# Performance work log

Hardware: AMD Instinct MI355X
Metric: run time of the kernel (lower is better)

## Reference

```python
"""Hybrid decoder trunk: DEPTH layers, each with (1) a parallel token-mixer block (MoBA block-sparse attention || multi-head latent attention) merged by per-channel sigmoid gates, (2) cross-attention into 256 memory tokens, (3) a SwiGLU FFN. Pre-RMSNorm, plain residual adds, final RMSNorm.
Inputs: x (BATCH, SEQ, D_MODEL) f32, mem (BATCH, 256, D_MODEL) f32, positions (BATCH, SEQ) int32, per-layer stacked weights.
Output: (BATCH, SEQ, D_MODEL).
"""
import math
import jax, jax.numpy as jnp
from jax import lax
import numpy as np

D_MODEL = 1024
BATCH = 16
SEQ = 2048
DEPTH = 4

MEM_LEN = 256
EPS = 1e-6
ROPE_THETA = 10000.0
A_HEADS = D_MODEL // 128
A_HEAD_DIM = 64
A_WIDTH = A_HEADS * A_HEAD_DIM
MOBA_BLOCK = 256
MOBA_TOPK = 3
MOBA_QCHUNK = 32
B_HEADS = D_MODEL // 128
B_NOPE = 64
B_ROPE = 32
B_VDIM = 64
B_Q_LORA = 3 * D_MODEL // 8
B_KV_LORA = D_MODEL // 4
B_WIDTH = B_HEADS * B_VDIM
ATTN_QBLOCK = 128
X_HEADS = 4
X_HEAD_DIM = 128
X_WIDTH = X_HEADS * X_HEAD_DIM
D_FF = ((8 * D_MODEL // 3 + 255) // 256) * 256
IN_WIDTH = 3 * A_WIDTH + B_Q_LORA + B_KV_LORA + B_ROPE + 2 * D_MODEL


F32 = jnp.float32


def rmsnorm(t, g):
    tf = t.astype(F32)
    y = tf * lax.rsqrt(jnp.mean(tf * tf, axis=-1, keepdims=True) + EPS)
    return (y * g.astype(F32)).astype(t.dtype)


def rope(t, pos):
    dim = t.shape[-1]
    half = dim // 2
    inv = jnp.exp(-math.log(ROPE_THETA) * (2.0 / dim) * jnp.arange(half, dtype=F32))
    ang = pos.astype(F32)[:, None, :, None] * inv
    cos, sin = jnp.cos(ang), jnp.sin(ang)
    tf = t.astype(F32)
    t1, t2 = tf[..., :half], tf[..., half:]
    return jnp.concatenate([t1 * cos - t2 * sin, t2 * cos + t1 * sin], axis=-1).astype(t.dtype)


def _heads(t, n):
    b, s, _ = t.shape
    return t.reshape(b, s, n, -1).transpose(0, 2, 1, 3)


def _merge(o):
    b, h, s, d = o.shape
    return o.transpose(0, 2, 1, 3).reshape(b, s, h * d)


def moba_attention(q, k, v):
    """q, k, v: (B, H, S, d). Each query scores fully-past key blocks by q . mean(k_block),
    gathers the top min(3, #past) blocks plus attends causally inside its own block."""
    b, h, s, d = q.shape
    nb = -(-s // MOBA_BLOCK)
    pad = nb * MOBA_BLOCK - s
    kp = jnp.pad(k, ((0, 0), (0, 0), (0, pad), (0, 0)))
    vp = jnp.pad(v, ((0, 0), (0, 0), (0, pad), (0, 0)))
    kb = kp.reshape(b, h, nb, MOBA_BLOCK, d)
    vb = vp.reshape(b, h, nb, MOBA_BLOCK, d)
    kbar = jnp.mean(kb.astype(F32), axis=3)
    n_sel = min(MOBA_TOPK, nb)
    scale = d ** -0.5
    bi = jnp.arange(b)[:, None, None, None]
    hi = jnp.arange(h)[None, :, None, None]
    blk_ids = jnp.arange(nb)
    slot_ids = jnp.arange(n_sel)
    own_offsets = jnp.arange(MOBA_BLOCK)

    def chunk(c):
        start = c * MOBA_QCHUNK
        qc = lax.dynamic_slice_in_dim(q, start, MOBA_QCHUNK, axis=2)
        tq = start + jnp.arange(MOBA_QCHUNK)
        cur = start // MOBA_BLOCK
        gate = jnp.einsum('bhcd,bhnd->bhcn', qc.astype(F32), kbar)
        gate = jnp.where(blk_ids < cur, gate, -jnp.inf)
        _, sel = lax.top_k(gate, n_sel)
        ks = kb[bi, hi, sel]
        vs = vb[bi, hi, sel]
        s_sel = jnp.einsum('bhcd,bhcnkd->bhcnk', qc, ks, preferred_element_type=F32) * scale
        s_sel = jnp.where((slot_ids < cur)[:, None], s_sel, -jnp.inf)
        s_sel = s_sel.reshape(b, h, MOBA_QCHUNK, n_sel * MOBA_BLOCK)
        k_own = lax.dynamic_slice_in_dim(kp, cur * MOBA_BLOCK, MOBA_BLOCK, axis=2)
        v_own = lax.dynamic_slice_in_dim(vp, cur * MOBA_BLOCK, MOBA_BLOCK, axis=2)
        kpos = cur * MOBA_BLOCK + own_offsets
        s_own = jnp.einsum('bhcd,bhkd->bhck', qc, k_own, preferred_element_type=F32) * scale
        s_own = jnp.where(kpos[None, :] <= tq[:, None], s_own, -jnp.inf)
        p = jax.nn.softmax(jnp.concatenate([s_sel, s_own], axis=-1), axis=-1)
        p_sel = p[..., :n_sel * MOBA_BLOCK].reshape(b, h, MOBA_QCHUNK, n_sel, MOBA_BLOCK).astype(v.dtype)
        p_own = p[..., n_sel * MOBA_BLOCK:].astype(v.dtype)
        return (jnp.einsum('bhcnk,bhcnkd->bhcd', p_sel, vs)
                + jnp.einsum('bhck,bhkd->bhcd', p_own, v_own))

    out = lax.map(chunk, jnp.arange(s // MOBA_QCHUNK))
    return out.transpose(1, 2, 0, 3, 4).reshape(b, h, s, d)


def mla_attention(q_nope, q_pe, k_nope, k_pe, v):
    """Causal MLA attention swept over 128-query blocks.
    q_nope, k_nope (B, H, S, NOPE); q_pe (B, H, S, ROPE); k_pe (B, S, ROPE) shared by all heads; v (B, H, S, VDIM)."""
    b, h, s, _ = q_nope.shape
    scale = (B_NOPE + B_ROPE) ** -0.5
    kpos = jnp.arange(s)

    def blk(i):
        st = i * ATTN_QBLOCK
        qn = lax.dynamic_slice_in_dim(q_nope, st, ATTN_QBLOCK, axis=2)
        qr = lax.dynamic_slice_in_dim(q_pe, st, ATTN_QBLOCK, axis=2)
        sc = (jnp.einsum('bhqd,bhkd->bhqk', qn, k_nope, preferred_element_type=F32)
              + jnp.einsum('bhqr,bkr->bhqk', qr, k_pe, preferred_element_type=F32)) * scale
        qpos = st + jnp.arange(ATTN_QBLOCK)
        sc = jnp.where(kpos[None, :] <= qpos[:, None], sc, -jnp.inf)
        p = jax.nn.softmax(sc, axis=-1).astype(v.dtype)
        return jnp.einsum('bhqk,bhkd->bhqd', p, v)

    out = lax.map(blk, jnp.arange(s // ATTN_QBLOCK))
    return out.transpose(1, 2, 0, 3, 4).reshape(b, h, s, B_VDIM)


def parallel_mixer(h, pos, w_in, q_lat_norm, w_uq, kv_lat_norm, w_ukv, w_branch_a, w_branch_b, w_out):
    splits = list(np.cumsum([A_WIDTH, A_WIDTH, A_WIDTH, B_Q_LORA, B_KV_LORA, B_ROPE, D_MODEL]))
    qa, ka, va, q_lat, kv_lat, k_pe, g_a, g_b = jnp.split(h @ w_in, splits, axis=-1)
    o_a = moba_attention(rope(_heads(qa, A_HEADS), pos), rope(_heads(ka, A_HEADS), pos), _heads(va, A_HEADS))
    q = _heads(rmsnorm(q_lat, q_lat_norm) @ w_uq, B_HEADS)
    q_nope, q_pe = q[..., :B_NOPE], rope(q[..., B_NOPE:], pos)
    kv = _heads(rmsnorm(kv_lat, kv_lat_norm) @ w_ukv, B_HEADS)
    k_nope, v_b = kv[..., :B_NOPE], kv[..., B_NOPE:]
    k_pe = rope(k_pe[:, None], pos)[:, 0]
    o_b = mla_attention(q_nope, q_pe, k_nope, k_pe, v_b)
    merged = (jax.nn.sigmoid(g_a) * (_merge(o_a) @ w_branch_a)
              + jax.nn.sigmoid(g_b) * (_merge(o_b) @ w_branch_b))
    return merged @ w_out


def memory_cross_attention(h, m, w_xq, w_xkv, w_xo):
    q = _heads(h @ w_xq, X_HEADS)
    k, v = jnp.split(m @ w_xkv, 2, axis=-1)
    k, v = _heads(k, X_HEADS), _heads(v, X_HEADS)
    sc = jnp.einsum('bhqd,bhkd->bhqk', q, k, preferred_element_type=F32) * (X_HEAD_DIM ** -0.5)
    p = jax.nn.softmax(sc, axis=-1).astype(v.dtype)
    return _merge(jnp.einsum('bhqk,bhkd->bhqd', p, v)) @ w_xo


def swiglu(h, w_gate_up, w_down):
    gt, up = jnp.split(h @ w_gate_up, 2, axis=-1)
    return (jax.nn.silu(gt) * up) @ w_down


def setup_inputs(seed: int = 0) -> dict:
    key = jax.random.key(seed)
    ks = jax.random.split(key, 24)
    out_scale = (2 * DEPTH) ** -0.5

    def dense(k, shape, fan_in, scale=1.0):
        return jax.random.normal(k, shape, F32) * (scale * fan_in ** -0.5)

    def gain(k, shape):
        return 1.0 + 0.05 * jax.random.normal(k, shape, F32)

    L = DEPTH
    offsets = jax.random.randint(ks[2], (BATCH,), 0, 1024, dtype=jnp.int32)
    positions = offsets[:, None] + jnp.arange(SEQ, dtype=jnp.int32)[None, :]
    return {
        "x": jax.random.normal(ks[0], (BATCH, SEQ, D_MODEL), F32),
        "mem": jax.random.normal(ks[1], (BATCH, MEM_LEN, D_MODEL), F32),
        "positions": positions,
        "norm_mix": gain(ks[3], (L, D_MODEL)),
        "w_in": dense(ks[4], (L, D_MODEL, IN_WIDTH), D_MODEL),
        "q_lat_norm": gain(ks[5], (L, B_Q_LORA)),
        "w_uq": dense(ks[6], (L, B_Q_LORA, B_HEADS * (B_NOPE + B_ROPE)), B_Q_LORA),
        "kv_lat_norm": gain(ks[7], (L, B_KV_LORA)),
        "w_ukv": dense(ks[8], (L, B_KV_LORA, B_HEADS * (B_NOPE + B_VDIM)), B_KV_LORA),
        "w_branch_a": dense(ks[9], (L, A_WIDTH, D_MODEL), A_WIDTH),
        "w_branch_b": dense(ks[10], (L, B_WIDTH, D_MODEL), B_WIDTH),
        "w_out": dense(ks[11], (L, D_MODEL, D_MODEL), D_MODEL, out_scale),
        "norm_xattn": gain(ks[12], (L, D_MODEL)),
        "norm_mem": gain(ks[13], (L, D_MODEL)),
        "w_xq": dense(ks[14], (L, D_MODEL, X_WIDTH), D_MODEL),
        "w_xkv": dense(ks[15], (L, D_MODEL, 2 * X_WIDTH), D_MODEL),
        "w_xo": dense(ks[16], (L, X_WIDTH, D_MODEL), X_WIDTH, out_scale),
        "norm_ffn": gain(ks[17], (L, D_MODEL)),
        "w_gate_up": dense(ks[18], (L, D_MODEL, 2 * D_FF), D_MODEL),
        "w_down": dense(ks[19], (L, D_FF, D_MODEL), D_FF, out_scale),
        "norm_final": gain(ks[20], (D_MODEL,)),
    }


def reference(x, mem, positions, norm_mix, w_in, q_lat_norm, w_uq, kv_lat_norm, w_ukv,
              w_branch_a, w_branch_b, w_out, norm_xattn, norm_mem, w_xq, w_xkv, w_xo,
              norm_ffn, w_gate_up, w_down, norm_final):
    for l in range(DEPTH):
        x = x + parallel_mixer(rmsnorm(x, norm_mix[l]), positions, w_in[l], q_lat_norm[l], w_uq[l],
                               kv_lat_norm[l], w_ukv[l], w_branch_a[l], w_branch_b[l], w_out[l])
        x = x + memory_cross_attention(rmsnorm(x, norm_xattn[l]), rmsnorm(mem, norm_mem[l]),
                                       w_xq[l], w_xkv[l], w_xo[l])
        x = x + swiglu(rmsnorm(x, norm_ffn[l]), w_gate_up[l], w_down[l])
    return rmsnorm(x, norm_final)
```

## Files before the change

kernel.hip:

```cpp
#include <hip/hip_runtime.h>
#include <hip/hip_cooperative_groups.h>
#include <cstdio>
#include <cstdint>
namespace cg = cooperative_groups;

#ifndef ONE_LAUNCH
#define ONE_LAUNCH 1
#endif

#ifndef PHMASK
#define PHMASK 0xFFFF
#endif
#ifndef P2MASK
#define P2MASK 0xF
#endif
#define P2ON(k) (((P2MASK) >> (k)) & 1)
#define PHON(k) (((PHMASK) >> (k)) & 1)
#define LAS __attribute__((address_space(3)))
typedef unsigned short bf16_t;
typedef short bf16x8 __attribute__((ext_vector_type(8)));
typedef float f32x4 __attribute__((ext_vector_type(4)));
typedef float f32x16 __attribute__((ext_vector_type(16)));
typedef unsigned u32x4 __attribute__((ext_vector_type(4)));
typedef unsigned u32x2 __attribute__((ext_vector_type(2)));

constexpr int NBATCH = 16, SEQ = 2048, DM = 1024, DEPTH = 4, MEMLEN = 256;
constexpr int M = NBATCH * SEQ;
constexpr int MM = NBATCH * MEMLEN;
constexpr int IN_W = 4256, IN_WP = 4352;
constexpr int DFF = 2816;
constexpr float EPS = 1e-6f;
// ... 9 lines not shown
constexpr size_t WS_QKVA = 100 * MiB;
constexpr size_t WS_LAT = 196 * MiB;
constexpr size_t WS_KVLAT = 228 * MiB;
constexpr size_t WS_GATES = 244 * MiB;
constexpr size_t WS_ACT = 100 * MiB;
constexpr size_t WS_KVB = 372 * MiB;
constexpr size_t WS_KVX = 436 * MiB;
constexpr size_t WS_MEMB = 444 * MiB;
constexpr size_t WS_KPE = 452 * MiB;
constexpr size_t WS_COSA = 454 * MiB, WS_SINA = 458 * MiB;
constexpr size_t WS_COSB = 462 * MiB, WS_SINB = 464 * MiB;
constexpr size_t WS_SSQ = 466 * MiB;
constexpr size_t WS_LSSQ = 468 * MiB;
constexpr size_t WS_RSTDM = 470 * MiB;
constexpr size_t WS_KBAR = 470 * MiB + 65536;
constexpr size_t WS_END = 471 * MiB;

__device__ __forceinline__ unsigned cvt_pk_bf16(float lo, float hi) { unsigned r; asm volatile("v_cvt_pk_bf16_f32 %0, %1, %2" : "=v"(r) : "v"(lo), "v"(hi)); return r; }
__device__ __forceinline__ float bf2f(unsigned short b) { return __uint_as_float(((unsigned)b) << 16); }
__device__ __forceinline__ float bflo(unsigned w) { return __uint_as_float(w << 16); }
__device__ __forceinline__ float bfhi(unsigned w) { return __uint_as_float(w & 0xffff0000u); }
__device__ __forceinline__ unsigned short f2bf1(float f) { return (unsigned short)(cvt_pk_bf16(f, 0.f) & 0xffffu); }

namespace pg8 {
constexpr int BM = 256, BK = 64, HALF = 128, HTB = HALF * BK * 2, STAGE_BYTES = 8 * HTB, NXCD = 8, WGM = 8;
__host__ __device__ __forceinline__ int lds_byte(int r, int c) { const int st = (r >> 4) * 2 + (c >> 5), rr = r & 15, cc = c & 31, ob = rr * 64 + cc * 2; return st * 1024 + (ob ^ (((ob >> 9) & 1) << 5)); }
__host__ __device__ __forceinline__ void stage_rc(int b, int& R, int& C) { const int st = b / 1024, sb = b % 1024, swz = sb ^ (((sb >> 9) & 1) << 5); R = (st >> 1) * 16 + swz / 64; C = (st & 1) * 32 + (swz % 64) / 2; }
__host__ __device__ __forceinline__ int perm32(int rho) { const int n = rho >> 4, i = rho & 15; return 8 * (i >> 2) + 4 * n + (i & 3); }

struct Unit { int pm, pn; };
struct Gemm { const bf16_t* A; const bf16_t* Bt; int M, N, K, lda; };
// ... 262 lines not shown
    const float* ssq; bf16_t* act;
    __device__ __forceinline__ void operator()(AccRef acc, const pg8::Unit& u, int wr, int wc, int fr, int fq) const {
#pragma unroll
        for (int ai = 0; ai < 2; ++ai)
#pragma unroll
            for (int m = 0; m < 4; ++m) {
                const int row = u.pm * 256 + ai * 128 + wr * 64 + m * 16 + fr;
                const float rs = rsqrtf(row_sum16(ssq + (size_t)row * 16, fq) * (1.0f / 1024.0f) + EPS);
                const f32x4 g0 = acc[ai][0][m][0] * rs, g1 = acc[ai][0][m][1] * rs, u0 = acc[ai][1][m][0] * rs, u1 = acc[ai][1][m][1] * rs;
                const f32x4 a0 = g0 * sig4(g0) * u0, a1 = g1 * sig4(g1) * u1;
                *(u32x4*)(act + (size_t)row * DFF + u.pn * 128 + wc * 32 + 8 * fq) = pack8(a0, a1);
            }
    }
};

template <int DQK, int DV, int MODE>
__device__ __forceinline__ void attn_unit(LAS unsigned char* lds, const int tid, const bf16_t* Qg, int ldq, const bf16_t* Kg, int ldk, const bf16_t* K2g,
                                          const bf16_t* Vg, int ldv, bf16_t* Og, int ldo, int qbase, int NT, const float* kbar, int cur) {
    constexpr int KS = DQK + 8, VS = 76;
    constexpr int KBUF = 64 * KS * 2, VBUF = DV * VS * 2;
    constexpr int KMAIN = (MODE == 1) ? 64 : DQK;
    constexpr int KCH = KMAIN / 8, NK = (64 * KCH) / 512, VCH = DV / 8, NV = (64 * VCH) / 512;
    constexpr int NJ = DQK / 16, ND = DV / 32;
    const int lane = tid & 63, wid = __builtin_amdgcn_readfirstlane(tid >> 6), r32 = lane & 31, hi = lane >> 5;
    bf16x8 qf[NJ];
    { const bf16_t* qrow = Qg + (size_t)(wid * 32 + r32) * ldq + 8 * hi;
#pragma unroll
      for (int j = 0; j < NJ; ++j) qf[j] = *(const bf16x8*)(qrow + 16 * j); }
    unsigned selmask = 0xffu;
    if (MODE == 0 && cur > 3) {
        float g[7];
#pragma unroll
        for (int j = 0; j < 7; ++j) {
            float a = 0.f;
            if (j < cur) {
#pragma unroll
                for (int jj = 0; jj < 4; ++jj) {
                    const f32x4 k0 = *(const f32x4*)(kbar + j * 64 + 16 * jj + 8 * hi), k1 = *(const f32x4*)(kbar + j * 64 + 16 * jj + 8 * hi + 4);
// ... 10 lines not shown
            int rank = 0;
#pragma unroll
            for (int i = 0; i < 7; ++i) if (i != j) rank += (i < cur && (g[i] > g[j] || (g[i] == g[j] && i < j))) ? 1 : 0;
            if (j < cur && rank < 3) sm |= (1u << j);
        }
        selmask = sm | (1u << cur);
    }
    u32x4 kreg[NK], vreg[NV], k2reg = {0u, 0u, 0u, 0u};
#define ATT_LOAD(t) do { \
    _Pragma("unroll") for (int i = 0; i < NK; ++i) { const int idx = tid + 512 * i, kv = idx / KCH, c = idx % KCH; kreg[i] = *(const u32x4*)(Kg + (size_t)(64 * (t) + kv) * ldk + 8 * c); } \
    if (MODE == 1) { if (tid < 256) k2reg = *(const u32x4*)(K2g + (size_t)(64 * (t) + (tid >> 2)) * 32 + 8 * (tid & 3)); } \
    _Pragma("unroll") for (int i = 0; i < NV; ++i) { const int idx = tid + 512 * i, kv = idx / VCH, c = idx % VCH; vreg[i] = *(const u32x4*)(Vg + (size_t)(64 * (t) + kv) * ldv + 8 * c); } } while (0)
#define ATT_STORE(buf) do { LAS unsigned char* kb_ = lds + (buf) * KBUF; LAS unsigned char* vb_ = lds + 2 * KBUF + (buf) * VBUF; \
    _Pragma("unroll") for (int i = 0; i < NK; ++i) { const int idx = tid + 512 * i, kv = idx / KCH, c = idx % KCH; *(LAS u32x4*)(kb_ + (kv * KS + 8 * c) * 2) = kreg[i]; } \
    if (MODE == 1) { if (tid < 256) *(LAS u32x4*)(kb_ + ((tid >> 2) * KS + 64 + 8 * (tid & 3)) * 2) = k2reg; } \
    _Pragma("unroll") for (int i = 0; i < NV; ++i) { const int idx = tid + 512 * i, kv = idx / VCH, c = idx % VCH; LAS unsigned short* vp_ = (LAS unsigned short*)(vb_ + ((8 * c) * VS + kv) * 2); \
        vp_[0 * VS] = (unsigned short)(vreg[i].x & 0xffffu); vp_[1 * VS] = (unsigned short)(vreg[i].x >> 16); vp_[2 * VS] = (unsigned short)(vreg[i].y & 0xffffu); vp_[3 * VS] = (unsigned short)(vreg[i].y >> 16); \
        vp_[4 * VS] = (unsigned short)(vreg[i].z & 0xffffu); vp_[5 * VS] = (unsigned short)(vreg[i].z >> 16); vp_[6 * VS] = (unsigned short)(vreg[i].w & 0xffffu); vp_[7 * VS] = (unsigned short)(vreg[i].w >> 16); } } while (0)
    ATT_LOAD(0); ATT_STORE(0);
    __syncthreads();
    f32x16 o[ND];
#pragma unroll
    for (int d0 = 0; d0 < ND; ++d0)
#pragma unroll
        for (int r = 0; r < 16; ++r) o[d0][r] = 0.f;
    float mrun = -INFINITY, lrun = 0.f;
    const int qabs = qbase + wid * 32 + r32;
    const int qwmax = qbase + wid * 32 + 31;
    for (int t = 0; t < NT; ++t) {
        const int buf = t & 1;
        if (t + 1 < NT) ATT_LOAD(t + 1);
        bool lane_ok = true, causal = false, active = true;
        if (MODE == 0) { const int blk = t >> 2; if (blk < cur) lane_ok = ((selmask >> blk) & 1u) != 0u; else causal = true; active = __any(lane_ok ? 1 : 0) != 0; }
        if (MODE == 1) { causal = (64 * t + 63 > qbase + wid * 32); active = (64 * t <= qwmax); }
        if (active) {
            const LAS unsigned char* kb = lds + buf * KBUF + (r32 * KS + 8 * hi) * 2;
            f32x16 s0, s1;
#pragma unroll
            for (int r = 0; r < 16; ++r) { s0[r] = 0.f; s1[r] = 0.f; }
#pragma unroll
            for (int j = 0; j < NJ; ++j) {
                const bf16x8 k0 = *(const LAS bf16x8*)(kb + j * 32), k1 = *(const LAS bf16x8*)(kb + 32 * KS * 2 + j * 32);
                s0 = __builtin_amdgcn_mfma_f32_32x32x16_bf16(k0, qf[j], s0, 0, 0, 0);
                s1 = __builtin_amdgcn_mfma_f32_32x32x16_bf16(k1, qf[j], s1, 0, 0, 0);
            }
            if (MODE != 2) {
                if (!lane_ok) {
#pragma unroll
                    for (int r = 0; r < 16; ++r) { s0[r] = -INFINITY; s1[r] = -INFINITY; }
                } else if (causal) {
                    const int kb0 = 64 * t + 4 * hi;
#pragma unroll
                    for (int r = 0; r < 16; ++r) { const int kv = kb0 + (r & 3) + 8 * (r >> 2); if (kv > qabs) s0[r] = -INFINITY; if (kv + 32 > qabs) s1[r] = -INFINITY; }
                }
            }
            float mx = fmaxf(s0[0], s1[0]);
#pragma unroll
            for (int r = 1; r < 16; ++r) mx = fmaxf(mx, fmaxf(s0[r], s1[r]));
            mx = fmaxf(mx, __shfl_xor(mx, 32));
            const float mnew = fmaxf(mrun, mx);
            const float muse = (mnew == -INFINITY) ? 0.f : mnew;
            const float alpha = __builtin_amdgcn_exp2f(mrun - muse);
            mrun = mnew;
            float ps = 0.f;
#pragma unroll
            for (int r = 0; r < 16; ++r) { s0[r] = __builtin_amdgcn_exp2f(s0[r] - muse); s1[r] = __builtin_amdgcn_exp2f(s1[r] - muse); ps += s0[r] + s1[r]; }
            lrun = lrun * alpha + ps;
#pragma unroll
            for (int d0 = 0; d0 < ND; ++d0)
#pragma unroll
                for (int r = 0; r < 16; ++r) o[d0][r] *= alpha;
            bf16x8 pb[4];
            { u32x4 w;
              w.x = cvt_pk_bf16(s0[0], s0[1]); w.y = cvt_pk_bf16(s0[2], s0[3]); w.z = cvt_pk_bf16(s0[4], s0[5]); w.w = cvt_pk_bf16(s0[6], s0[7]); pb[0] = __builtin_bit_cast(bf16x8, w);
              w.x = cvt_pk_bf16(s0[8], s0[9]); w.y = cvt_pk_bf16(s0[10], s0[11]); w.z = cvt_pk_bf16(s0[12], s0[13]); w.w = cvt_pk_bf16(s0[14], s0[15]); pb[1] = __builtin_bit_cast(bf16x8, w);
              w.x = cvt_pk_bf16(s1[0], s1[1]); w.y = cvt_pk_bf16(s1[2], s1[3]); w.z = cvt_pk_bf16(s1[4], s1[5]); w.w = cvt_pk_bf16(s1[6], s1[7]); pb[2] = __builtin_bit_cast(bf16x8, w);
              w.x = cvt_pk_bf16(s1[8], s1[9]); w.y = cvt_pk_bf16(s1[10], s1[11]); w.z = cvt_pk_bf16(s1[12], s1[13]); w.w = cvt_pk_bf16(s1[14], s1[15]); pb[3] = __builtin_bit_cast(bf16x8, w); }
            const LAS unsigned char* vb = lds + 2 * KBUF + buf * VBUF + (r32 * VS + 4 * hi) * 2;
#pragma unroll
            for (int d0 = 0; d0 < ND; ++d0)
#pragma unroll
                for (int kk = 0; kk < 4; ++kk) {
                    const u32x2 a = *(const LAS u32x2*)(vb + (32 * d0 * VS + 16 * kk) * 2), b = *(const LAS u32x2*)(vb + (32 * d0 * VS + 16 * kk + 8) * 2);
                    const u32x4 w = {a.x, a.y, b.x, b.y};
                    o[d0] = __builtin_amdgcn_mfma_f32_32x32x16_bf16(__builtin_bit_cast(bf16x8, w), pb[kk], o[d0], 0, 0, 0);
                }
        }
        if (t + 1 < NT) ATT_STORE(buf ^ 1);
        __syncthreads();
    }
#undef ATT_LOAD
#undef ATT_STORE
    lrun += __shfl_xor(lrun, 32);
    const float inv = 1.0f / lrun;
    bf16_t* orow = Og + (size_t)(wid * 32 + r32) * ldo + 4 * hi;
#pragma unroll
    for (int d0 = 0; d0 < ND; ++d0)
#pragma unroll
        for (int rg = 0; rg < 4; ++rg) {
            u32x2 w; w.x = cvt_pk_bf16(o[d0][4 * rg] * inv, o[d0][4 * rg + 1] * inv); w.y = cvt_pk_bf16(o[d0][4 * rg + 2] * inv, o[d0][4 * rg + 3] * inv);
// ... 18 lines not shown
        u32x4 o; o.x = cvt_pk_bf16(s[0 * 33], s[1 * 33]); o.y = cvt_pk_bf16(s[2 * 33], s[3 * 33]); o.z = cvt_pk_bf16(s[4 * 33], s[5 * 33]); o.w = cvt_pk_bf16(s[6 * 33], s[7 * 33]);
        *(u32x4*)(WT + (size_t)map(n0 + n) * K + k0 + 8 * c) = o; }
    asm volatile("s_waitcnt lgkmcnt(0)" ::: "memory");
}
__device__ __forceinline__ int map_in(int n) {
    if (n < 1024) { const int base = n & 512, mm = n & 511, head = mm >> 6, e = mm & 63; return base + 256 * (head >> 2) + 128 * (e >> 5) + 32 * (head & 3) + (e & 31); }
    if (n < 1920) return n;
    if (n < 2176) return 2048 + (n - 1920);
    if (n < 2208) return 1920 + (n - 2176);
    return 2304 + (n - 2208);
}
__device__ __forceinline__ int map_uq(int n) { const int head = n / 96, e = n % 96; if (e < 64) return 64 * head + e; const int r = e - 64; return 512 + 128 * (r >> 4) + 16 * head + (r & 15); }
__device__ __forceinline__ int map_gu(int n) { if (n < DFF) return 256 * (n >> 7) + (n & 127); const int a = n - DFF; return 256 * (a >> 7) + 128 + (a & 127); }
__device__ __forceinline__ int map_id(int n) { return n; }

struct Args {
    const float* x; const float* mem; const int* pos;
    const float* norm_mix; const float* w_in; const float* q_lat_norm; const float* w_uq; const float* kv_lat_norm; const float* w_ukv;
    const float* w_ba; const float* w_bb; const float* w_out; const float* norm_x; const float* norm_mem; const float* w_xq; const float* w_xkv; const float* w_xo;
    const float* norm_ffn; const float* w_gu; const float* w_dn; const float* norm_final;
    float* out; unsigned char* ws; int ph_lo, ph_hi;
};

constexpr int PH_PER_LAYER = 11, N_PHASES = DEPTH * PH_PER_LAYER + 1;
constexpr int LDS_TOTAL = pg8::STAGE_BYTES;

__global__ void __launch_bounds__(512, 2) fwd_kernel(Args a_in) {
    __shared__ __attribute__((aligned(16))) unsigned char lds_raw[LDS_TOTAL];
    LAS unsigned char* lds = (LAS unsigned char*)lds_raw;
    const int ph_lo = a_in.ph_lo, ph_hi = a_in.ph_hi;
    for (int ph = ph_lo; ph < ph_hi; ++ph) {
        if (ph > ph_lo) { cg::this_grid().sync(); }
        int tid = threadIdx.x; asm volatile("" : "+v"(tid));
        int G = gridDim.x, bx = blockIdx.x; asm volatile("" : "+s"(G), "+s"(bx));
        const int lane = tid & 63, wave = __builtin_amdgcn_readfirstlane(tid >> 6);
        const int vcu = (G % 8 == 0) ? (bx % 8) * (G / 8) + bx / 8 : bx;
        const int gw = vcu * 8 + wave, NGW = G * 8;
        const __attribute__((address_space(4))) Args* ap = (const __attribute__((address_space(4))) Args*)__builtin_amdgcn_kernarg_segment_ptr(); asm volatile("" : "+s"(ap));
        const __attribute__((address_space(4))) Args& a = *ap;
        unsigned char* ws = a.ws; float* aout = a.out; const float* ax = a.x;
        asm volatile("" : "+s"(ws), "+s"(aout), "+s"(ax));
        bf16_t* Win_t = (bf16_t*)(ws + WS_WIN); bf16_t* Wuq_t = (bf16_t*)(ws + WS_WUQ); bf16_t* Wukv_t = (bf16_t*)(ws + WS_WUKV);
        bf16_t* Wba_t = (bf16_t*)(ws + WS_WBA); bf16_t* Wbb_t = (bf16_t*)(ws + WS_WBB); bf16_t* Wout_t = (bf16_t*)(ws + WS_WOUT);
        bf16_t* Wxq_t = (bf16_t*)(ws + WS_WXQ); bf16_t* Wxkv_t = (bf16_t*)(ws + WS_WXKV); bf16_t* Wxo_t = (bf16_t*)(ws + WS_WXO);
        bf16_t* Wgu_t = (bf16_t*)(ws + WS_WGU); bf16_t* Wdn_t = (bf16_t*)(ws + WS_WDN);
        bf16_t* XB = (bf16_t*)(ws + WS_XB); bf16_t* QB = (bf16_t*)(ws + WS_XB);
        bf16_t* QKVA = (bf16_t*)(ws + WS_QKVA); bf16_t* QX = (bf16_t*)(ws + WS_QKVA);
// ... 11 lines not shown
                const float s = ((p0.x + p0.y) + (p0.z + p0.w)) + ((p1.x + p1.y) + (p1.z + p1.w)) + ((p2.x + p2.y) + (p2.z + p2.w)) + ((p3.x + p3.y) + (p3.z + p3.w));
                const float rs = rsqrtf(s * (1.0f / 1024.0f) + EPS);
                f32x4* xr = (f32x4*)(aout + (size_t)row * DM) + lane; const f32x4* gr = (const f32x4*)a.norm_final + lane;
#pragma unroll
                for (int j = 0; j < 4; ++j) { const f32x4 v = xr[64 * j], g = gr[64 * j]; xr[64 * j] = v * rs * g; }
            }
            continue;
        }
        const int l = ph / PH_PER_LAYER, p = ph % PH_PER_LAYER;
        const float* xin = (l == 0 && p == 5) ? ax : aout;
        if (!PHON(p)) continue;
        if (p == 0) {
            LAS float* scr = (LAS float*)(lds + wave * 16384);
            constexpr int I_IN = 16 * (IN_W / 32), I_UQ = 6 * 24, I_UKV = 4 * 32, I_BA = 8 * 32, I_OUT = 16 * 32, I_XQ = 16 * 16, I_XKV = 16 * 32, I_XO = 8 * 32, I_GU = 16 * (2 * DFF / 32), I_DN = (DFF / 64) * 32;
            constexpr int NIT = I_IN + I_UQ + I_UKV + 2 * I_BA + I_OUT + I_XQ + I_XKV + I_XO + I_GU + I_DN;
            for (int it = gw; it < NIT; it += NGW) {
                int r = it;
                if (r < I_IN) { transpose_item(a.w_in + (size_t)l * DM * IN_W, DM, IN_W, Win_t, a.norm_mix + l * DM, scr, r, lane, map_in); continue; } r -= I_IN;
                if (r < I_UQ) { transpose_item(a.w_uq + (size_t)l * 384 * 768, 384, 768, Wuq_t, a.q_lat_norm + l * 384, scr, r, lane, map_uq); continue; } r -= I_UQ;
                if (r < I_UKV) { transpose_item(a.w_ukv + (size_t)l * 256 * 1024, 256, 1024, Wukv_t, a.kv_lat_norm + l * 256, scr, r, lane, map_id); continue; } r -= I_UKV;
                if (r < I_BA) { transpose_item(a.w_ba + (size_t)l * 512 * 1024, 512, 1024, Wba_t, nullptr, scr, r, lane, map_id); continue; } r -= I_BA;
                if (r < I_BA) { transpose_item(a.w_bb + (size_t)l * 512 * 1024, 512, 1024, Wbb_t, nullptr, scr, r, lane, map_id); continue; } r -= I_BA;
                if (r < I_OUT) { transpose_item(a.w_out + (size_t)l * 1024 * 1024, 1024, 1024, Wout_t, nullptr, scr, r, lane, map_id); continue; } r -= I_OUT;
                if (r < I_XQ) { transpose_item(a.w_xq + (size_t)l * 1024 * 512, 1024, 512, Wxq_t, a.norm_x + l * DM, scr, r, lane, map_id); continue; } r -= I_XQ;
                if (r < I_XKV) { transpose_item(a.w_xkv + (size_t)l * 1024 * 1024, 1024, 1024, Wxkv_t, a.norm_mem + l * DM, scr, r, lane, map_id); continue; } r -= I_XKV;
                if (r < I_XO) { transpose_item(a.w_xo + (size_t)l * 512 * 1024, 512, 1024, Wxo_t, nullptr, scr, r, lane, map_id); continue; } r -= I_XO;
                if (r < I_GU) { transpose_item(a.w_gu + (size_t)l * 1024 * 2 * DFF, 1024, 2 * DFF, Wgu_t, a.norm_ffn + l * DM, scr, r, lane, map_gu); continue; } r -= I_GU;
                transpose_item(a.w_dn + (size_t)l * DFF * 1024, DFF, 1024, Wdn_t, nullptr, scr, r, lane, map_id);
            }
            for (int i = vcu * 512 + tid; i < 96 * 1024 / 8; i += G * 512) *(u32x4*)(Win_t + (size_t)1952 * 1024 + (size_t)i * 8) = (u32x4){0u, 0u, 0u, 0u};
// ... 10 lines not shown
                    for (int j = 0; j < 4; ++j) { u32x2 w; w.x = cvt_pk_bf16(v[j].x, v[j].y); w.y = cvt_pk_bf16(v[j].z, v[j].w); o8[64 * j] = w; }
                    if (ism) { if (lane == 0) RSTDM[r] = rsqrtf(s * (1.0f / 1024.0f) + EPS); }
                    else if (lane < 16) SSQ[(size_t)r * 16 + lane] = (lane == 0) ? s : 0.f;
                }
                for (int i = vcu * 512 + tid; i < M * 32; i += G * 512) {
                    const int row = i >> 5, k = i & 31; const float posf = (float)a.pos[row];
                    const float inv = expf(-9.210340371976184f * (2.0f / 64.0f) * (float)k);
                    float sn, cs; sincosf(posf * inv, &sn, &cs); COSA[i] = cs; SINA[i] = sn;
                    if (k < 16) { const float invb = expf(-9.210340371976184f * (2.0f / 32.0f) * (float)k); float sb, cb; sincosf(posf * invb, &sb, &cb); COSB[row * 16 + k] = cb; SINB[row * 16 + k] = sb; }
                }
            }
            __syncthreads();
        } else if (p == 1) {
            pg8::Gemm g{XB, Win_t, M, IN_WP, DM, DM}; pg8::StaticOrder S; S.init(M, IN_WP, G, bx);
            EpiIn E{SSQ, QKVA, LAT, KVLAT, GATES, LSSQ, COSA, SINA};
            pg8::gemm_phase(lds, tid, g, S, E);
        } else if (p == 2) {
            if (P2ON(0)) { LAS float* red = (LAS float*)lds;
              for (int it = vcu; it < 128 * 8; it += G) {
                  const int bh = it >> 3, j = it & 7, b = bh >> 3, h = bh & 7;
                  const bf16_t* kp = QKVA + (size_t)(b * SEQ + j * 256 + wave * 32) * 1536 + 512 + h * 64 + lane;
                  float s = 0.f;
#pragma unroll 8
                  for (int r = 0; r < 32; ++r) s += bf2f(kp[(size_t)r * 1536]);
                  red[wave * 64 + lane] = s;
                  __syncthreads();
                  if (wave == 0) { float t = 0.f;
#pragma unroll
                      for (int w = 0; w < 8; ++w) t += red[w * 64 + lane];
                      KBAR[(size_t)it * 64 + lane] = t * (1.0f / 256.0f); }
                  __syncthreads();
// ... 5 lines not shown
                  KPE[(size_t)row * 32 + k] = f2bf1(x1 * c - x2 * s); KPE[(size_t)row * 32 + 16 + k] = f2bf1(x2 * c + x1 * s);
              }
              __syncthreads(); }
            if (P2ON(1)) { unsigned char* w = ws; int tl = tid; asm volatile("" : "+s"(w), "+v"(tl));
              pg8::Gemm g{(bf16_t*)(w + WS_LAT), (bf16_t*)(w + WS_WUQ), M, 768, 384, 512}; pg8::StaticOrder S; S.init(M, 768, G, bx);
              EpiUq E{(float*)(w + WS_LSSQ), (bf16_t*)(w + WS_XB), (float*)(w + WS_COSB), (float*)(w + WS_SINB)}; pg8::gemm_phase(lds, tl, g, S, E); }
            if (P2ON(2)) { unsigned char* w = ws; int tl = tid; asm volatile("" : "+s"(w), "+v"(tl));
              pg8::Gemm g{(bf16_t*)(w + WS_KVLAT), (bf16_t*)(w + WS_WUKV), M, 1024, 256, 256}; pg8::StaticOrder S; S.init(M, 1024, G, G - 1 - bx);
              EpiRowScale<0> E{(float*)(w + WS_LSSQ), (bf16_t*)(w + WS_KVB), 1024, 1.f}; pg8::gemm_phase(lds, tl, g, S, E); }
            if (P2ON(3)) { unsigned char* w = ws; int tl = tid; asm volatile("" : "+s"(w), "+v"(tl));
              pg8::Gemm g{(bf16_t*)(w + WS_MEMB), (bf16_t*)(w + WS_WXKV), MM, 1024, 1024, 1024}; pg8::StaticOrder S; S.init(MM, 1024, G, (bx + 128) % G);
              EpiRowScale<1> E{(float*)(w + WS_RSTDM), (bf16_t*)(w + WS_KVX), 1024, 1.f}; pg8::gemm_phase(lds, tl, g, S, E); }
        } else if (p == 3) {
            for (int v = vcu; v < 256; v += G) {
                const int bh = v >> 1, b = bh >> 3, h = bh & 7;
#pragma unroll 1
                for (int i = 0; i < 4; ++i) {
                    const int cur = (v & 1) ? ((i == 0) ? 2 : (i == 1) ? 5 : (i == 2) ? 3 : 4) : ((i == 0) ? 0 : (i == 1) ? 7 : (i == 2) ? 1 : 6);
                    const size_t rowb = (size_t)b * SEQ, rowq = rowb + cur * 256;
                    attn_unit<64, 64, 0>(lds, tid, QKVA + rowq * 1536 + h * 64, 1536, QKVA + rowb * 1536 + 512 + h * 64, 1536, nullptr,
                                         QKVA + rowb * 1536 + 1024 + h * 64, 1536, QKVA + rowq * 1536 + h * 64, 1536, cur * 256, 4 * (cur + 1), KBAR + (size_t)bh * 512, cur);
                }
#pragma unroll 1
                for (int i = 0; i < 4; ++i) {
                    const int cur = (v & 1) ? ((i == 0) ? 2 : (i == 1) ? 5 : (i == 2) ? 3 : 4) : ((i == 0) ? 0 : (i == 1) ? 7 : (i == 2) ? 1 : 6);
                    const size_t rowb = (size_t)b * SEQ, rowq = rowb + cur * 256;
                    attn_unit<96, 64, 1>(lds, tid, QB + rowq * 768 + h * 96, 768, KVB + rowb * 1024 + h * 128, 1024, KPE + rowb * 32,
                                         KVB + rowb * 1024 + h * 128 + 64, 1024, OB + rowq * 512 + h * 64, 512, cur * 256, 4 * (cur + 1), nullptr, cur);
                }
            }
        } else if (p == 4) {
            { unsigned char* w = ws; int tl = tid; asm volatile("" : "+s"(w), "+v"(tl));
              pg8::Gemm g{(bf16_t*)(w + WS_QKVA), (bf16_t*)(w + WS_WBA), M, 1024, 512, 1536}; pg8::StaticOrder S; S.init(M, 1024, G, bx); EpiBranch<0> E{(bf16_t*)(w + WS_GATES)}; pg8::gemm_phase(lds, tl, g, S, E); }
            { unsigned char* w = ws; int tl = tid; asm volatile("" : "+s"(w), "+v"(tl));
              pg8::Gemm g{(bf16_t*)(w + WS_LAT), (bf16_t*)(w + WS_WBB), M, 1024, 512, 512}; pg8::StaticOrder S; S.init(M, 1024, G, bx); EpiBranch<1> E{(bf16_t*)(w + WS_GATES)}; pg8::gemm_phase(lds, tl, g, S, E); }
        } else if (p == 5) {
            pg8::Gemm g{GATES, Wout_t, M, 1024, 1024, 2048}; pg8::StaticOrder S; S.init(M, 1024, G, bx);
            EpiRes E{xin, aout, XB, SSQ}; pg8::gemm_phase(lds, tid, g, S, E);
        } else if (p == 6) {
            pg8::Gemm g{XB, Wxq_t, M, 512, 1024, 1024}; pg8::StaticOrder S; S.init(M, 512, G, bx);
            EpiRowScale<2> E{SSQ, QX, 512, C2X}; pg8::gemm_phase(lds, tid, g, S, E);
        } else if (p == 7) {
            for (int un = vcu * 2; un < 512; un += 2 * G)
#pragma unroll 1
                for (int i = 0; i < 2; ++i) {
                    const int unit = un + i, bh = unit >> 3, qb = unit & 7, b = bh >> 2, h = bh & 3;
                    const size_t rowq = (size_t)b * SEQ + qb * 256, rowm = (size_t)b * MEMLEN;
                    attn_unit<128, 128, 2>(lds, tid, QX + rowq * 512 + h * 128, 512, KVX + rowm * 1024 + h * 128, 1024, nullptr,
                                           KVX + rowm * 1024 + 512 + h * 128, 1024, QX + rowq * 512 + h * 128, 512, 0, 4, nullptr, 0);
                }
        } else if (p == 8) {
            pg8::Gemm g{QX, Wxo_t, M, 1024, 512, 512}; pg8::StaticOrder S; S.init(M, 1024, G, bx);
            EpiRes E{aout, aout, XB, SSQ}; pg8::gemm_phase(lds, tid, g, S, E);
        } else if (p == 9) {
            pg8::Gemm g{XB, Wgu_t, M, 2 * DFF, 1024, 1024}; pg8::StaticOrder S; S.init(M, 2 * DFF, G, bx);
            EpiGU E{SSQ, ACT}; pg8::gemm_phase(lds, tid, g, S, E);
        } else {
            pg8::Gemm g{ACT, Wdn_t, M, 1024, DFF, DFF}; pg8::StaticOrder S; S.init(M, 1024, G, bx);
            EpiRes E{aout, aout, XB, SSQ}; pg8::gemm_phase(lds, tid, g, S, E);
        }
    }
}

extern "C" void kernel_launch(void* const* d_in, const int* in_sizes, int n_in, void* d_out, int out_size, void* d_ws, size_t ws_size, hipStream_t stream) {
    static int grid = 0;
    if (grid == 0) {
        if (n_in != 21 || in_sizes[0] != M * DM || out_size != M * DM || ws_size < WS_END) {
            fprintf(stderr, "kernel_launch: unexpected shapes (n_in %d, in0 %d, out %d, ws %zu); nothing launched\n", n_in, n_in > 0 ? in_sizes[0] : -1, out_size, ws_size); grid = -1; return; }
        int dev = 0, cus = 0, per_cu = 0;
        hipGetDevice(&dev); hipDeviceGetAttribute(&cus, hipDeviceAttributeMultiprocessorCount, dev);
        if (hipOccupancyMaxActiveBlocksPerMultiprocessor(&per_cu, (const void*)fwd_kernel, 512, 0) != hipSuccess || per_cu < 1) per_cu = 1;
        (void)hipGetLastError();
        grid = cus * 1;
        if (grid <= 0) grid = 256;
    }
    if (grid < 0) return;
    Args a{};
    a.x = (const float*)d_in[0]; a.mem = (const float*)d_in[1]; a.pos = (const int*)d_in[2];
    a.norm_mix = (const float*)d_in[3]; a.w_in = (const float*)d_in[4]; a.q_lat_norm = (const float*)d_in[5]; a.w_uq = (const float*)d_in[6];
    a.kv_lat_norm = (const float*)d_in[7]; a.w_ukv = (const float*)d_in[8]; a.w_ba = (const float*)d_in[9]; a.w_bb = (const float*)d_in[10]; a.w_out = (const float*)d_in[11];
    a.norm_x = (const float*)d_in[12]; a.norm_mem = (const float*)d_in[13]; a.w_xq = (const float*)d_in[14]; a.w_xkv = (const float*)d_in[15]; a.w_xo = (const float*)d_in[16];
    a.norm_ffn = (const float*)d_in[17]; a.w_gu = (const float*)d_in[18]; a.w_dn = (const float*)d_in[19]; a.norm_final = (const float*)d_in[20];
    a.out = (float*)d_out; a.ws = (unsigned char*)d_ws;
#if ONE_LAUNCH
    a.ph_lo = 0; a.ph_hi = N_PHASES;
    void* args[] = {&a};
    hipError_t e = hipLaunchCooperativeKernel((const void*)fwd_kernel, dim3(grid), dim3(512), args, 0, stream);
    if (e != hipSuccess) fprintf(stderr, "cooperative launch failed: %s (grid %d)\n", hipGetErrorString(e), grid);
#else
    for (int ph = 0; ph < N_PHASES; ++ph) {
        a.ph_lo = ph; a.ph_hi = ph + 1;
        hipLaunchKernelGGL(fwd_kernel, dim3(grid), dim3(512), 0, stream, a);
    }
#endif
}
```

Before: 8.785 ms.

## Add hierarchical XCD grid barrier, transpose-read V layout, and lazy softmax rescaling

Replaces cooperative grid syncs after the first phase with a custom two-level barrier: blocks count per XCD, then one representative per XCD joins a top-level counter, with spin timeouts. The attention tile stores V untransposed in 16-byte chunks and reads it with ds_read_tr16_b64 instead of scattered 2-byte stores. The online softmax only rescales when the running max rises above a threshold, so most tiles skip the rescale of the accumulators. It also adds DUP/XSYNC macros for duplicating phases as timing probes, which are off by default. Risks include barrier correctness, overflow from the lazy max with threshold 8, and an extra memset per launch.

```diff
diff --git a/kernel.hip b/kernel.hip
--- a/kernel.hip
+++ b/kernel.hip
@@ -15,6 +15,13 @@
 #define P2MASK 0xF
 #endif
 #define P2ON(k) (((P2MASK) >> (k)) & 1)
+#ifndef DUPMASK
+#define DUPMASK 0
+#endif
+#ifndef XSYNC
+#define XSYNC 0
+#endif
+#define DUP(k) (((DUPMASK) >> (k)) & 1)
 #define PHON(k) (((PHMASK) >> (k)) & 1)
 #define LAS __attribute__((address_space(3)))
 typedef unsigned short bf16_t;
@@ -54,7 +61,8 @@
 constexpr size_t WS_LSSQ = 468 * MiB;
 constexpr size_t WS_RSTDM = 470 * MiB;
 constexpr size_t WS_KBAR = 470 * MiB + 65536;
-constexpr size_t WS_END = 471 * MiB;
+constexpr size_t WS_CTL = 471 * MiB;
+constexpr size_t WS_END = 472 * MiB;
 
 __device__ __forceinline__ unsigned cvt_pk_bf16(float lo, float hi) { unsigned r; asm volatile("v_cvt_pk_bf16_f32 %0, %1, %2" : "=v"(r) : "v"(lo), "v"(hi)); return r; }
 __device__ __forceinline__ float bf2f(unsigned short b) { return __uint_as_float(((unsigned)b) << 16); }
@@ -347,14 +355,17 @@
     }
 };
 
+typedef short v4i16_t __attribute__((ext_vector_type(4)));
+__device__ __forceinline__ v4i16_t vtr(const LAS unsigned char* p) { return __builtin_amdgcn_ds_read_tr16_b64_v4i16((LAS v4i16_t*)p); }
 template <int DQK, int DV, int MODE>
 __device__ __forceinline__ void attn_unit(LAS unsigned char* lds, const int tid, const bf16_t* Qg, int ldq, const bf16_t* Kg, int ldk, const bf16_t* K2g,
                                           const bf16_t* Vg, int ldv, bf16_t* Og, int ldo, int qbase, int NT, const float* kbar, int cur) {
-    constexpr int KS = DQK + 8, VS = 76;
-    constexpr int KBUF = 64 * KS * 2, VBUF = DV * VS * 2;
+    constexpr int KS = DQK + 8;
+    constexpr int KBUF = 64 * KS * 2, VBUF = (DV / 32) * 4096;
     constexpr int KMAIN = (MODE == 1) ? 64 : DQK;
     constexpr int KCH = KMAIN / 8, NK = (64 * KCH) / 512, VCH = DV / 8, NV = (64 * VCH) / 512;
     constexpr int NJ = DQK / 16, ND = DV / 32;
+    constexpr float THR = 8.0f;
     const int lane = tid & 63, wid = __builtin_amdgcn_readfirstlane(tid >> 6), r32 = lane & 31, hi = lane >> 5;
     bf16x8 qf[NJ];
     { const bf16_t* qrow = Qg + (size_t)(wid * 32 + r32) * ldq + 8 * hi;
@@ -395,9 +406,7 @@
 #define ATT_STORE(buf) do { LAS unsigned char* kb_ = lds + (buf) * KBUF; LAS unsigned char* vb_ = lds + 2 * KBUF + (buf) * VBUF; \
     _Pragma("unroll") for (int i = 0; i < NK; ++i) { const int idx = tid + 512 * i, kv = idx / KCH, c = idx % KCH; *(LAS u32x4*)(kb_ + (kv * KS + 8 * c) * 2) = kreg[i]; } \
     if (MODE == 1) { if (tid < 256) *(LAS u32x4*)(kb_ + ((tid >> 2) * KS + 64 + 8 * (tid & 3)) * 2) = k2reg; } \
-    _Pragma("unroll") for (int i = 0; i < NV; ++i) { const int idx = tid + 512 * i, kv = idx / VCH, c = idx % VCH; LAS unsigned short* vp_ = (LAS unsigned short*)(vb_ + ((8 * c) * VS + kv) * 2); \
-        vp_[0 * VS] = (unsigned short)(vreg[i].x & 0xffffu); vp_[1 * VS] = (unsigned short)(vreg[i].x >> 16); vp_[2 * VS] = (unsigned short)(vreg[i].y & 0xffffu); vp_[3 * VS] = (unsigned short)(vreg[i].y >> 16); \
-        vp_[4 * VS] = (unsigned short)(vreg[i].z & 0xffffu); vp_[5 * VS] = (unsigned short)(vreg[i].z >> 16); vp_[6 * VS] = (unsigned short)(vreg[i].w & 0xffffu); vp_[7 * VS] = (unsigned short)(vreg[i].w >> 16); } } while (0)
+    _Pragma("unroll") for (int i = 0; i < NV; ++i) { const int idx = tid + 512 * i, kv = idx / VCH, c = idx % VCH; *(LAS u32x4*)(vb_ + (c >> 2) * 4096 + kv * 64 + (c & 3) * 16) = vreg[i]; } } while (0)
     ATT_LOAD(0); ATT_STORE(0);
     __syncthreads();
     f32x16 o[ND];
@@ -405,20 +414,22 @@
     for (int d0 = 0; d0 < ND; ++d0)
 #pragma unroll
         for (int r = 0; r < 16; ++r) o[d0][r] = 0.f;
-    float mrun = -INFINITY, lrun = 0.f;
+    f32x16 negm;
+#pragma unroll
+    for (int r = 0; r < 16; ++r) negm[r] = 0.f;
+    float mref = 0.f, lrun = 0.f;
     const int qabs = qbase + wid * 32 + r32;
     const int qwmax = qbase + wid * 32 + 31;
+    const int vlane = (4 * hi + ((lane & 15) >> 2)) * 64 + ((lane >> 4) & 1) * 32 + (lane & 3) * 8;
     for (int t = 0; t < NT; ++t) {
         const int buf = t & 1;
         if (t + 1 < NT) ATT_LOAD(t + 1);
         bool lane_ok = true, causal = false, active = true;
-        if (MODE == 0) { const int blk = t >> 2; if (blk < cur) lane_ok = ((selmask >> blk) & 1u) != 0u; else causal = true; active = __any(lane_ok ? 1 : 0) != 0; }
+        if (MODE == 0) { const int blk = t >> 2; if (blk < cur) lane_ok = ((selmask >> blk) & 1u) != 0u; else causal = (64 * t + 63 > qbase + wid * 32); active = (__any(lane_ok ? 1 : 0) != 0) && (64 * t <= qwmax); }
         if (MODE == 1) { causal = (64 * t + 63 > qbase + wid * 32); active = (64 * t <= qwmax); }
         if (active) {
             const LAS unsigned char* kb = lds + buf * KBUF + (r32 * KS + 8 * hi) * 2;
-            f32x16 s0, s1;
-#pragma unroll
-            for (int r = 0; r < 16; ++r) { s0[r] = 0.f; s1[r] = 0.f; }
+            f32x16 s0 = negm, s1 = negm;
 #pragma unroll
             for (int j = 0; j < NJ; ++j) {
                 const bf16x8 k0 = *(const LAS bf16x8*)(kb + j * 32), k1 = *(const LAS bf16x8*)(kb + 32 * KS * 2 + j * 32);
@@ -435,36 +446,42 @@
                     for (int r = 0; r < 16; ++r) { const int kv = kb0 + (r & 3) + 8 * (r >> 2); if (kv > qabs) s0[r] = -INFINITY; if (kv + 32 > qabs) s1[r] = -INFINITY; }
                 }
             }
-            float mx = fmaxf(s0[0], s1[0]);
-#pragma unroll
-            for (int r = 1; r < 16; ++r) mx = fmaxf(mx, fmaxf(s0[r], s1[r]));
+            float mxa = fmaxf(fmaxf(s0[0], s0[1]), s1[0]), mxb = fmaxf(fmaxf(s0[2], s0[3]), s1[1]);
+            mxa = fmaxf(fmaxf(mxa, s1[2]), s1[3]);
+#pragma unroll
+            for (int r = 4; r < 16; r += 4) { mxa = fmaxf(fmaxf(mxa, s0[r]), s0[r + 1]); mxb = fmaxf(fmaxf(mxb, s0[r + 2]), s0[r + 3]); mxa = fmaxf(fmaxf(mxa, s1[r]), s1[r + 1]); mxb = fmaxf(fmaxf(mxb, s1[r + 2]), s1[r + 3]); }
+            float mx = fmaxf(mxa, mxb);
             mx = fmaxf(mx, __shfl_xor(mx, 32));
-            const float mnew = fmaxf(mrun, mx);
-            const float muse = (mnew == -INFINITY) ? 0.f : mnew;
-            const float alpha = __builtin_amdgcn_exp2f(mrun - muse);
-            mrun = mnew;
-            float ps = 0.f;
-#pragma unroll
-            for (int r = 0; r < 16; ++r) { s0[r] = __builtin_amdgcn_exp2f(s0[r] - muse); s1[r] = __builtin_amdgcn_exp2f(s1[r] - muse); ps += s0[r] + s1[r]; }
-            lrun = lrun * alpha + ps;
-#pragma unroll
-            for (int d0 = 0; d0 < ND; ++d0)
-#pragma unroll
-                for (int r = 0; r < 16; ++r) o[d0][r] *= alpha;
+            if (__any(mx > THR ? 1 : 0)) {
+                const float dl = (mx > THR) ? mx : 0.f;
+                mref += dl;
+#pragma unroll
+                for (int r = 0; r < 16; ++r) { s0[r] -= dl; s1[r] -= dl; negm[r] = -mref; }
+                const float alpha = __builtin_amdgcn_exp2f(-dl);
+                lrun *= alpha;
+#pragma unroll
+                for (int d0 = 0; d0 < ND; ++d0)
+#pragma unroll
+                    for (int r = 0; r < 16; ++r) o[d0][r] *= alpha;
+            }
+            float psa = 0.f, psb = 0.f;
+#pragma unroll
+            for (int r = 0; r < 16; ++r) { s0[r] = __builtin_amdgcn_exp2f(s0[r]); s1[r] = __builtin_amdgcn_exp2f(s1[r]); psa += s0[r]; psb += s1[r]; }
+            lrun += psa + psb;
             bf16x8 pb[4];
             { u32x4 w;
               w.x = cvt_pk_bf16(s0[0], s0[1]); w.y = cvt_pk_bf16(s0[2], s0[3]); w.z = cvt_pk_bf16(s0[4], s0[5]); w.w = cvt_pk_bf16(s0[6], s0[7]); pb[0] = __builtin_bit_cast(bf16x8, w);
               w.x = cvt_pk_bf16(s0[8], s0[9]); w.y = cvt_pk_bf16(s0[10], s0[11]); w.z = cvt_pk_bf16(s0[12], s0[13]); w.w = cvt_pk_bf16(s0[14], s0[15]); pb[1] = __builtin_bit_cast(bf16x8, w);
               w.x = cvt_pk_bf16(s1[0], s1[1]); w.y = cvt_pk_bf16(s1[2], s1[3]); w.z = cvt_pk_bf16(s1[4], s1[5]); w.w = cvt_pk_bf16(s1[6], s1[7]); pb[2] = __builtin_bit_cast(bf16x8, w);
               w.x = cvt_pk_bf16(s1[8], s1[9]); w.y = cvt_pk_bf16(s1[10], s1[11]); w.z = cvt_pk_bf16(s1[12], s1[13]); w.w = cvt_pk_bf16(s1[14], s1[15]); pb[3] = __builtin_bit_cast(bf16x8, w); }
-            const LAS unsigned char* vb = lds + 2 * KBUF + buf * VBUF + (r32 * VS + 4 * hi) * 2;
+            const LAS unsigned char* vb = lds + 2 * KBUF + buf * VBUF + vlane;
 #pragma unroll
             for (int d0 = 0; d0 < ND; ++d0)
 #pragma unroll
                 for (int kk = 0; kk < 4; ++kk) {
-                    const u32x2 a = *(const LAS u32x2*)(vb + (32 * d0 * VS + 16 * kk) * 2), b = *(const LAS u32x2*)(vb + (32 * d0 * VS + 16 * kk + 8) * 2);
-                    const u32x4 w = {a.x, a.y, b.x, b.y};
-                    o[d0] = __builtin_amdgcn_mfma_f32_32x32x16_bf16(__builtin_bit_cast(bf16x8, w), pb[kk], o[d0], 0, 0, 0);
+                    const v4i16_t a = vtr(vb + d0 * 4096 + kk * 1024), b = vtr(vb + d0 * 4096 + kk * 1024 + 512);
+                    const bf16x8 vf = {a[0], a[1], a[2], a[3], b[0], b[1], b[2], b[3]};
+                    o[d0] = __builtin_amdgcn_mfma_f32_32x32x16_bf16(vf, pb[kk], o[d0], 0, 0, 0);
                 }
         }
         if (t + 1 < NT) ATT_STORE(buf ^ 1);
@@ -513,6 +530,67 @@
 __device__ __forceinline__ int map_gu(int n) { if (n < DFF) return 256 * (n >> 7) + (n & 127); const int a = n - DFF; return 256 * (a >> 7) + 128 + (a & 127); }
 __device__ __forceinline__ int map_id(int n) { return n; }
 
+#define XB_TMO      128
+#define XB_XCNT(j)  (256  + 64 * (j))
+#define XB_XSUB(j)  (1280 + 64 * (j))
+#define XB_XGEN(j)  (2304 + 64 * (j))
+#define XB_TOP      3328
+#define XB_TOPGEN   3392
+#define XCD_BAR_WORDS 3456
+#define XB_SPIN_CAP (1u << 18)
+__device__ __forceinline__ unsigned xb_ld(unsigned* p)              { return __hip_atomic_load(p, __ATOMIC_RELAXED, __HIP_MEMORY_SCOPE_AGENT); }
+__device__ __forceinline__ unsigned xb_add(unsigned* p, unsigned v) { return __hip_atomic_fetch_add(p, v, __ATOMIC_RELAXED, __HIP_MEMORY_SCOPE_AGENT); }
+__device__ __forceinline__ unsigned xb_xcc_id() { return (unsigned)__builtin_amdgcn_s_getreg((3 << 11) | 20) & 0xFu; }
+#define XB_SPIN(cond, bar) do { unsigned _sp = 0; while (cond) { __builtin_amdgcn_s_sleep(1); \
+    if ((++_sp & 255u) == 0u) { if (xb_ld(&(bar)[XB_TMO])) break; if (_sp > XB_SPIN_CAP) { atomicAdd(&(bar)[XB_TMO], 1u); break; } } } } while (0)
+struct XcdBarrier { unsigned* bar; unsigned x; volatile LAS unsigned* st; };
+__device__ __forceinline__ XcdBarrier xcd_barrier_post(unsigned* bar, volatile LAS unsigned* st) {
+    XcdBarrier b; b.bar = bar; b.x = xb_xcc_id(); b.st = st;
+    if (threadIdx.x == 0) (void)xb_add(&bar[XB_XCNT(b.x)], 1u);
+    return b;
+}
+__device__ __forceinline__ void xcd_barrier_complete(unsigned* bar, unsigned x, unsigned& nloc, unsigned& nx) {
+    const unsigned G = gridDim.x * gridDim.y * gridDim.z;
+    unsigned sum, cnt, mine, sp = 0u;
+    for (;;) {
+        sum = 0u; cnt = 0u; mine = 0u;
+#pragma unroll
+        for (unsigned j = 0; j < 16; ++j) { const unsigned c = xb_ld(&bar[XB_XCNT(j)]); sum += c; cnt += (c > 0u) ? 1u : 0u; mine = (j == x) ? c : mine; }
+        if (sum == G) break;
+        __builtin_amdgcn_s_sleep(1);
+        if ((++sp & 255u) == 0u) { if (xb_ld(&bar[XB_TMO])) break; if (sp > XB_SPIN_CAP) { atomicAdd(&bar[XB_TMO], 1u); break; } }
+    }
+    nloc = mine > 0u ? mine : 1u; nx = cnt > 0u ? cnt : 1u;
+}
+__device__ __forceinline__ void xcd_barrier(const XcdBarrier& b) {
+    asm volatile("s_waitcnt vmcnt(0)" ::: "memory");
+    __syncthreads();
+    if (threadIdx.x == 0) {
+        unsigned* bar = b.bar;
+        __builtin_amdgcn_s_waitcnt(0);
+        unsigned nloc = b.st[0], nx = b.st[1];
+        if (nloc == 0u) { xcd_barrier_complete(bar, b.x, nloc, nx); b.st[0] = nloc; b.st[1] = nx; }
+        const unsigned old = xb_add(&bar[XB_XSUB(b.x)], 1u);
+        const unsigned gen = old / nloc;
+        if (old + 1u == (gen + 1u) * nloc) {
+            __builtin_amdgcn_fence(__ATOMIC_RELEASE, "agent");
+            asm volatile("s_waitcnt vmcnt(0)" ::: "memory");
+            const unsigned og = xb_add(&bar[XB_TOP], 1u);
+            const unsigned tg = og / nx;
+            if (og + 1u == (tg + 1u) * nx) xb_add(&bar[XB_TOPGEN], 1u);
+            else XB_SPIN(xb_ld(&bar[XB_TOPGEN]) == tg, bar);
+            __builtin_amdgcn_fence(__ATOMIC_ACQUIRE, "agent");
+            xb_add(&bar[XB_XGEN(b.x)], 1u);
+            asm volatile("s_waitcnt vmcnt(0)" ::: "memory");
+        } else {
+            XB_SPIN(xb_ld(&bar[XB_XGEN(b.x)]) == gen, bar);
+            __builtin_amdgcn_fence(__ATOMIC_ACQUIRE, "agent");
+            asm volatile("s_waitcnt vmcnt(0)" ::: "memory");
+        }
+    }
+    __syncthreads();
+}
+
 struct Args {
     const float* x; const float* mem; const int* pos;
     const float* norm_mix; const float* w_in; const float* q_lat_norm; const float* w_uq; const float* kv_lat_norm; const float* w_ukv;
@@ -528,8 +606,13 @@
     __shared__ __attribute__((aligned(16))) unsigned char lds_raw[LDS_TOTAL];
     LAS unsigned char* lds = (LAS unsigned char*)lds_raw;
     const int ph_lo = a_in.ph_lo, ph_hi = a_in.ph_hi;
+    __shared__ __attribute__((aligned(16))) unsigned bar_st[4];
+    if (threadIdx.x < 4) bar_st[threadIdx.x] = 0u;
+    __syncthreads();
+    XcdBarrier bar; bar.bar = (unsigned*)(a_in.ws + WS_CTL); bar.x = 0; bar.st = (volatile LAS unsigned*)bar_st;
+    if (ph_hi - ph_lo > 1) bar = xcd_barrier_post((unsigned*)(a_in.ws + WS_CTL), (volatile LAS unsigned*)bar_st);
     for (int ph = ph_lo; ph < ph_hi; ++ph) {
-        if (ph > ph_lo) { cg::this_grid().sync(); }
+        if (ph > ph_lo) { if (ph == ph_lo + 1) cg::this_grid().sync(); else xcd_barrier(bar); if (XSYNC) { xcd_barrier(bar); xcd_barrier(bar); } }
         int tid = threadIdx.x; asm volatile("" : "+v"(tid));
         int G = gridDim.x, bx = blockIdx.x; asm volatile("" : "+s"(G), "+s"(bx));
         const int lane = tid & 63, wave = __builtin_amdgcn_readfirstlane(tid >> 6);
@@ -571,6 +654,7 @@
             LAS float* scr = (LAS float*)(lds + wave * 16384);
             constexpr int I_IN = 16 * (IN_W / 32), I_UQ = 6 * 24, I_UKV = 4 * 32, I_BA = 8 * 32, I_OUT = 16 * 32, I_XQ = 16 * 16, I_XKV = 16 * 32, I_XO = 8 * 32, I_GU = 16 * (2 * DFF / 32), I_DN = (DFF / 64) * 32;
             constexpr int NIT = I_IN + I_UQ + I_UKV + 2 * I_BA + I_OUT + I_XQ + I_XKV + I_XO + I_GU + I_DN;
+            for (int rep = 0; rep < 1 + DUP(0); ++rep)
             for (int it = gw; it < NIT; it += NGW) {
                 int r = it;
                 if (r < I_IN) { transpose_item(a.w_in + (size_t)l * DM * IN_W, DM, IN_W, Win_t, a.norm_mix + l * DM, scr, r, lane, map_in); continue; } r -= I_IN;
@@ -611,7 +695,7 @@
         } else if (p == 1) {
             pg8::Gemm g{XB, Win_t, M, IN_WP, DM, DM}; pg8::StaticOrder S; S.init(M, IN_WP, G, bx);
             EpiIn E{SSQ, QKVA, LAT, KVLAT, GATES, LSSQ, COSA, SINA};
-            pg8::gemm_phase(lds, tid, g, S, E);
+            for (int rep = 0; rep < 1 + DUP(1); ++rep) { int tl = tid; asm volatile("" : "+v"(tl)); pg8::gemm_phase(lds, tl, g, S, E); }
         } else if (p == 2) {
             if (P2ON(0)) { LAS float* red = (LAS float*)lds;
               for (int it = vcu; it < 128 * 8; it += G) {
@@ -647,13 +731,15 @@
         } else if (p == 3) {
             for (int v = vcu; v < 256; v += G) {
                 const int bh = v >> 1, b = bh >> 3, h = bh & 7;
+                for (int rep = DUP(3) ? 0 : 1; rep < 2; ++rep)
 #pragma unroll 1
                 for (int i = 0; i < 4; ++i) {
                     const int cur = (v & 1) ? ((i == 0) ? 2 : (i == 1) ? 5 : (i == 2) ? 3 : 4) : ((i == 0) ? 0 : (i == 1) ? 7 : (i == 2) ? 1 : 6);
                     const size_t rowb = (size_t)b * SEQ, rowq = rowb + cur * 256;
                     attn_unit<64, 64, 0>(lds, tid, QKVA + rowq * 1536 + h * 64, 1536, QKVA + rowb * 1536 + 512 + h * 64, 1536, nullptr,
-                                         QKVA + rowb * 1536 + 1024 + h * 64, 1536, QKVA + rowq * 1536 + h * 64, 1536, cur * 256, 4 * (cur + 1), KBAR + (size_t)bh * 512, cur);
-                }
+                                         QKVA + rowb * 1536 + 1024 + h * 64, 1536, rep ? QKVA + rowq * 1536 + h * 64 : (bf16_t*)(ws + 473 * MiB) + rowq * 512 + h * 64, rep ? 1536 : 512, cur * 256, 4 * (cur + 1), KBAR + (size_t)bh * 512, cur);
+                }
+                for (int rep = 0; rep < 1 + DUP(4); ++rep)
 #pragma unroll 1
                 for (int i = 0; i < 4; ++i) {
                     const int cur = (v & 1) ? ((i == 0) ? 2 : (i == 1) ? 5 : (i == 2) ? 3 : 4) : ((i == 0) ? 0 : (i == 1) ? 7 : (i == 2) ? 1 : 6);
@@ -675,19 +761,20 @@
             EpiRowScale<2> E{SSQ, QX, 512, C2X}; pg8::gemm_phase(lds, tid, g, S, E);
         } else if (p == 7) {
             for (int un = vcu * 2; un < 512; un += 2 * G)
+                for (int rep = DUP(7) ? 0 : 1; rep < 2; ++rep)
 #pragma unroll 1
                 for (int i = 0; i < 2; ++i) {
                     const int unit = un + i, bh = unit >> 3, qb = unit & 7, b = bh >> 2, h = bh & 3;
                     const size_t rowq = (size_t)b * SEQ + qb * 256, rowm = (size_t)b * MEMLEN;
                     attn_unit<128, 128, 2>(lds, tid, QX + rowq * 512 + h * 128, 512, KVX + rowm * 1024 + h * 128, 1024, nullptr,
-                                           KVX + rowm * 1024 + 512 + h * 128, 1024, QX + rowq * 512 + h * 128, 512, 0, 4, nullptr, 0);
+                                           KVX + rowm * 1024 + 512 + h * 128, 1024, (rep ? QX : (bf16_t*)(ws + 473 * MiB)) + rowq * 512 + h * 128, 512, 0, 4, nullptr, 0);
                 }
         } else if (p == 8) {
             pg8::Gemm g{QX, Wxo_t, M, 1024, 512, 512}; pg8::StaticOrder S; S.init(M, 1024, G, bx);
             EpiRes E{aout, aout, XB, SSQ}; pg8::gemm_phase(lds, tid, g, S, E);
         } else if (p == 9) {
             pg8::Gemm g{XB, Wgu_t, M, 2 * DFF, 1024, 1024}; pg8::StaticOrder S; S.init(M, 2 * DFF, G, bx);
-            EpiGU E{SSQ, ACT}; pg8::gemm_phase(lds, tid, g, S, E);
+            EpiGU E{SSQ, ACT}; for (int rep = 0; rep < 1 + DUP(9); ++rep) { int tl = tid; asm volatile("" : "+v"(tl)); pg8::gemm_phase(lds, tl, g, S, E); }
         } else {
             pg8::Gemm g{ACT, Wdn_t, M, 1024, DFF, DFF}; pg8::StaticOrder S; S.init(M, 1024, G, bx);
             EpiRes E{aout, aout, XB, SSQ}; pg8::gemm_phase(lds, tid, g, S, E);
@@ -716,6 +803,7 @@
     a.norm_ffn = (const float*)d_in[17]; a.w_gu = (const float*)d_in[18]; a.w_dn = (const float*)d_in[19]; a.norm_final = (const float*)d_in[20];
     a.out = (float*)d_out; a.ws = (unsigned char*)d_ws;
 #if ONE_LAUNCH
+    if (hipMemsetAsync((char*)d_ws + WS_CTL, 0, 65536, stream) != hipSuccess) { fprintf(stderr, "kernel_launch: memset of the barrier words failed\n"); return; }
     a.ph_lo = 0; a.ph_hi = N_PHASES;
     void* args[] = {&a};
     hipError_t e = hipLaunchCooperativeKernel((const void*)fwd_kernel, dim3(grid), dim3(512), args, 0, stream);
```

Result: faster. 7.932 ms (-9.7%).
